# Performance work log

Measured on AMD Instinct MI355X. Metric: run time of the kernel, lower is better.

## Reference

```python
"""Bidirectional hybrid encoder block with parallel head groups (Hymba-style).

Inputs:
  x              (BATCH, SEQ, D_MODEL) float32 residual-stream tokens
  meta_tokens    (N_META, D_MODEL) learned meta tokens prepended to every sequence
  per-layer parameters stacked on a leading DEPTH axis (see setup_inputs)
Output:
  (BATCH, SEQ, D_MODEL): final-RMSNorm'd trunk output with meta tokens dropped.

Each layer:
  h += W_out [ RMSNorm_a(GQA attention group) ++ RMSNorm_f(Fourier group) ]  (from one W_in on RMSNorm(h))
  h += W_down relu(W_up RMSNorm(h))^2
"""
import math
import jax, jax.numpy as jnp
from jax import lax

D_MODEL = 1024
BATCH = 2
SEQ = 16384
DEPTH = 1

N_META = 16
GRID_W = 64
HEAD_DIM = 128
N_Q_HEADS = 4
N_KV_HEADS = 2
Q_GROUP = N_Q_HEADS // N_KV_HEADS
ATTN_W = N_Q_HEADS * HEAD_DIM
KV_W = N_KV_HEADS * HEAD_DIM
N_FOURIER_GROUPS = 4
FOURIER_GROUP_W = 128
FOURIER_W = N_FOURIER_GROUPS * FOURIER_GROUP_W
MIX_W = ATTN_W + FOURIER_W
IN_PROJ_W = ATTN_W + 2 * KV_W + FOURIER_W
D_FF = 4 * D_MODEL
Q_BLOCK = 128
ROPE_THETA = 10000.0
ROPE_AXIS_DIM = HEAD_DIM // 2
RMS_EPS = 1e-6


def rms_norm(x, g):
    xf = x.astype(jnp.float32)
    y = xf * lax.rsqrt(jnp.mean(xf * xf, axis=-1, keepdims=True) + RMS_EPS)
    return (y * g.astype(jnp.float32)).astype(x.dtype)


def grid_positions(n_tok):
    rows_count = n_tok // GRID_W
    real_row = jnp.repeat(jnp.arange(rows_count, dtype=jnp.float32), GRID_W)
    real_col = jnp.tile(jnp.arange(GRID_W, dtype=jnp.float32), rows_count)
    meta_row = jnp.full((N_META,), -1.0, dtype=jnp.float32)
    meta_col = jnp.arange(N_META, dtype=jnp.float32)
    return jnp.concatenate([meta_row, real_row]), jnp.concatenate([meta_col, real_col])


def rope_angles(pos):
    inv_freq = ROPE_THETA ** (-jnp.arange(0, ROPE_AXIS_DIM, 2, dtype=jnp.float32) / ROPE_AXIS_DIM)
    ang = pos[:, None] * inv_freq[None, :]
    return jnp.cos(ang), jnp.sin(ang)


def _rotate(x, cos, sin):
    c = cos[None, :, None, :]
    s = sin[None, :, None, :]
    x1, x2 = jnp.split(x, 2, axis=-1)
    return jnp.concatenate([x1 * c - x2 * s, x2 * c + x1 * s], axis=-1)


def axial_rope(x, cos_r, sin_r, cos_c, sin_c):
    xf = x.astype(jnp.float32)
    xr = _rotate(xf[..., :ROPE_AXIS_DIM], cos_r, sin_r)
    xc = _rotate(xf[..., ROPE_AXIS_DIM:], cos_c, sin_c)
    return jnp.concatenate([xr, xc], axis=-1).astype(x.dtype)


def block_attention(q, k, v):
    b, l, _, d = q.shape
    scale = 1.0 / math.sqrt(d)
    qt = q.reshape(b, l, N_KV_HEADS, Q_GROUP, d).transpose(0, 2, 3, 1, 4)
    kt = k.transpose(0, 2, 1, 3)
    vt = v.transpose(0, 2, 1, 3)

    def attend(qb):
        s = jnp.einsum('bkgqd,bksd->bkgqs', qb, kt).astype(jnp.float32) * scale
        p = jax.nn.softmax(s, axis=-1).astype(vt.dtype)
        return jnp.einsum('bkgqs,bksd->bkgqd', p, vt)

    out_meta = attend(qt[:, :, :, :N_META])
    n_real = l - N_META
    nb = n_real // Q_BLOCK
    qr = qt[:, :, :, N_META:].reshape(b, N_KV_HEADS, Q_GROUP, nb, Q_BLOCK, d)
    qr = jnp.moveaxis(qr, 3, 0)
    out_real = lax.map(attend, qr)
    out_real = jnp.moveaxis(out_real, 0, 3).reshape(b, N_KV_HEADS, Q_GROUP, n_real, d)
    out = jnp.concatenate([out_meta, out_real], axis=3)
    return out.transpose(0, 3, 1, 2, 4).reshape(b, l, ATTN_W)


def fourier_mix(u, w_f):
    b, l, _ = u.shape
    ug = u.reshape(b, l, N_FOURIER_GROUPS, FOURIER_GROUP_W).astype(jnp.float32)
    f = jnp.fft.fft2(ug, axes=(1, 3), norm='ortho').real.astype(u.dtype)
    y = jnp.einsum('blgc,gcd->blgd', f, w_f)
    return y.reshape(b, l, FOURIER_W)


def setup_inputs(seed: int = 0) -> dict:
    key = jax.random.key(seed)
    ks = jax.random.split(key, 16)
    f32 = jnp.float32

    def gain(k, shape):
        return 1.0 + 0.02 * jax.random.normal(k, shape, f32)

    x = jax.random.normal(ks[0], (BATCH, SEQ, D_MODEL), f32)
    meta_tokens = jax.random.normal(ks[1], (N_META, D_MODEL), f32)
    g_mix = gain(ks[2], (DEPTH, D_MODEL))
    w_in = jax.random.normal(ks[3], (DEPTH, D_MODEL, IN_PROJ_W), f32) * D_MODEL ** -0.5
    g_q = gain(ks[4], (DEPTH, HEAD_DIM))
    g_k = gain(ks[5], (DEPTH, HEAD_DIM))
    w_fourier = jax.random.normal(ks[6], (DEPTH, N_FOURIER_GROUPS, FOURIER_GROUP_W, FOURIER_GROUP_W), f32) * FOURIER_GROUP_W ** -0.5
    g_attn_out = gain(ks[7], (DEPTH, ATTN_W))
    g_fourier_out = gain(ks[8], (DEPTH, FOURIER_W))
    w_out = jax.random.normal(ks[9], (DEPTH, MIX_W, D_MODEL), f32) * MIX_W ** -0.5
    g_mlp = gain(ks[10], (DEPTH, D_MODEL))
    w_up = jax.random.normal(ks[11], (DEPTH, D_MODEL, D_FF), f32) * D_MODEL ** -0.5
    w_down = jax.random.normal(ks[12], (DEPTH, D_FF, D_MODEL), f32) * D_FF ** -0.5
    g_final = gain(ks[13], (D_MODEL,))
    return {'x': x, 'meta_tokens': meta_tokens, 'g_mix': g_mix, 'w_in': w_in, 'g_q': g_q, 'g_k': g_k,
            'w_fourier': w_fourier, 'g_attn_out': g_attn_out, 'g_fourier_out': g_fourier_out, 'w_out': w_out,
            'g_mlp': g_mlp, 'w_up': w_up, 'w_down': w_down, 'g_final': g_final}


def reference(x, meta_tokens, g_mix, w_in, g_q, g_k, w_fourier, g_attn_out, g_fourier_out, w_out,
              g_mlp, w_up, w_down, g_final):
    b, n_tok, d = x.shape
    meta = jnp.broadcast_to(meta_tokens[None].astype(x.dtype), (b, N_META, d))
    h = jnp.concatenate([meta, x], axis=1)
    l = h.shape[1]

    row, col = grid_positions(n_tok)
    cos_r, sin_r = rope_angles(row)
    cos_c, sin_c = rope_angles(col)

    for i in range(DEPTH):
        hn = rms_norm(h, g_mix[i])
        proj = hn @ w_in[i]
        q = proj[..., :ATTN_W].reshape(b, l, N_Q_HEADS, HEAD_DIM)
        k = proj[..., ATTN_W:ATTN_W + KV_W].reshape(b, l, N_KV_HEADS, HEAD_DIM)
        v = proj[..., ATTN_W + KV_W:ATTN_W + 2 * KV_W].reshape(b, l, N_KV_HEADS, HEAD_DIM)
        u = proj[..., ATTN_W + 2 * KV_W:]
        q = axial_rope(rms_norm(q, g_q[i]), cos_r, sin_r, cos_c, sin_c)
        k = axial_rope(rms_norm(k, g_k[i]), cos_r, sin_r, cos_c, sin_c)
        attn = block_attention(q, k, v)
        four = fourier_mix(u, w_fourier[i])
        mixed = jnp.concatenate([rms_norm(attn, g_attn_out[i]), rms_norm(four, g_fourier_out[i])], axis=-1)
        h = h + mixed @ w_out[i]
        m = rms_norm(h, g_mlp[i])
        h = h + jnp.square(jax.nn.relu(m @ w_up[i])) @ w_down[i]

    return rms_norm(h, g_final)[:, N_META:]
```

## Files before the change

kernel.hip:

```cpp
#include <hip/hip_runtime.h>
#include <hip/hip_bf16.h>
#include <cstdio>
#include <cstdint>

constexpr int BATCH = 2, SEQ = 16384, DM = 1024, NMETA = 16, LTOK = SEQ + NMETA, HQ = 4, HKV = 2, DFF = 4096, NPROJ = 1536;
constexpr int MR = BATCH * SEQ;
constexpr int MPAD = MR + 256;
constexpr int LPA = 16512;
constexpr int FN1 = 80, FN2 = 205;
constexpr float RMS_EPS = 1e-6f;
namespace pg8 {
#define PG8_LAS __attribute__((address_space(3)))
typedef unsigned short bf16_t;
typedef short bf16x8 __attribute__((ext_vector_type(8)));
typedef float f32x4 __attribute__((ext_vector_type(4)));
typedef unsigned u32x4 __attribute__((ext_vector_type(4)));
constexpr int BM = 256, BK = 64, HALF = 128, HTB = HALF * BK * 2  , STAGE_BYTES = 8 * HTB, NXCD = 8, WGM = 8;

__host__ __device__ __forceinline__ int lds_byte(int r, int c) { const int st = (r >> 4) * 2 + (c >> 5), rr = r & 15, cc = c & 31, ob = rr * 64 + cc * 2; return st * 1024 + (ob ^ (((ob >> 9) & 1) << 5)); }
__host__ __device__ __forceinline__ void stage_rc(int b, int& R, int& C) { const int st = b / 1024, sb = b % 1024, swz = sb ^ (((sb >> 9) & 1) << 5); R = (st >> 1) * 16 + swz / 64; C = (st & 1) * 32 + (swz % 64) / 2; }
__host__ __device__ __forceinline__ int perm32(int rho) { const int n = rho >> 4, i = rho & 15; return 8 * (i >> 2) + 4 * n + (i & 3); }

struct Unit { int pm, pn; };
struct Gemm { const bf16_t* A; const bf16_t* Bt; int M, N, K; };
// ... 262 lines not shown
namespace att {
using bf16x8 = __attribute__((ext_vector_type(8))) short;
using s16x4  = __attribute__((ext_vector_type(4))) short;
using f32x16 = __attribute__((ext_vector_type(16))) float;
using u32x4  = __attribute__((ext_vector_type(4))) unsigned;
constexpr int D = 128, NW = 8, QBLK = 32, KVBLK = 64, NT = 257;
constexpr float SCALE = 0.088388347648318440f;
constexpr float THR = 8.f;
constexpr int LDQ = D, LDK = D;
constexpr size_t SHM_V = KVBLK * D * 2, SHM_K = KVBLK * D * 2, SHM_ATTN = 2 * SHM_V + 2 * SHM_K + NW * 64 * 4;
#define KSWZ(row, colB) ((row) * 256 + ((colB) ^ (((row) & 7) << 4)))
#define SBAR() __builtin_amdgcn_sched_barrier(0)
__device__ __forceinline__ int crow(int r, int hi) { return (r & 3) + 8 * (r >> 2) + 4 * hi; }
__device__ __forceinline__ unsigned cvtpk(float lo, float hi) { unsigned r; asm volatile("v_cvt_pk_bf16_f32 %0, %1, %2" : "=v"(r) : "v"(lo), "v"(hi)); return r; }

__device__ __forceinline__ void partialSM(f32x16& p0, f32x16& p1, float& m_reg, float& mn, float& alpha) {
  constexpr float C = SCALE * 1.4426950408889634f;
  float pmax = p0[0]; for (int r = 1; r < 16; ++r) pmax = fmaxf(pmax, p0[r]); for (int r = 0; r < 16; ++r) pmax = fmaxf(pmax, p1[r]);
  { auto rr = __builtin_amdgcn_permlane32_swap(__float_as_uint(pmax), __float_as_uint(pmax), false, false);
    pmax = fmaxf(__uint_as_float(rr[0]), __uint_as_float(rr[1])); }
  if (__builtin_expect(__all(pmax - m_reg <= THR / SCALE), 1)) { mn = m_reg; alpha = 1.f; }
  else { mn = fmaxf(m_reg, pmax); alpha = __builtin_amdgcn_exp2f((m_reg - mn) * C); m_reg = mn; }
  float mnC = -mn * C;
  for (int r = 0; r < 16; ++r) p0[r] = fmaf(p0[r], C, mnC); for (int r = 0; r < 16; ++r) p1[r] = fmaf(p1[r], C, mnC);
  for (int r = 0; r < 16; ++r) p0[r] = __builtin_amdgcn_exp2f(p0[r]);
}
__device__ __forceinline__ void finishSM(f32x16& p0, f32x16& p1, float alpha, float& l_reg, bf16x8& pa0, bf16x8& pa1, bf16x8& pa2, bf16x8& pa3) {
  for (int r = 0; r < 16; ++r) p1[r] = __builtin_amdgcn_exp2f(p1[r]);
  float ps = 0; for (int r = 0; r < 16; ++r) ps += p0[r]; for (int r = 0; r < 16; ++r) ps += p1[r];
  { auto rr = __builtin_amdgcn_permlane32_swap(__float_as_uint(ps), __float_as_uint(ps), false, false);
    ps = __uint_as_float(rr[0]) + __uint_as_float(rr[1]); }
  l_reg = l_reg * alpha + ps;
#define PK4(P, BASE, OUT) do { unsigned a0 = cvtpk(P[BASE + 0], P[BASE + 1]), a1 = cvtpk(P[BASE + 2], P[BASE + 3]);   \
    unsigned b0 = cvtpk(P[BASE + 4], P[BASE + 5]), b1 = cvtpk(P[BASE + 6], P[BASE + 7]);                              \
    auto r0 = __builtin_amdgcn_permlane32_swap(a0, b0, false, false); auto r1 = __builtin_amdgcn_permlane32_swap(a1, b1, false, false); \
    u32x4 w = {r0[0], r1[0], r0[1], r1[1]}; OUT = *reinterpret_cast<bf16x8*>(&w); } while (0)
  PK4(p0, 0, pa0); PK4(p0, 8, pa1); PK4(p1, 0, pa2); PK4(p1, 8, pa3);
#undef PK4
}
__device__ __forceinline__ void qkt(f32x16& p0, f32x16& p1, const unsigned short* Ks, const bf16x8* qr, int r32, int hi) {
  p0 = f32x16{}; p1 = f32x16{};
  for (int d0 = 0; d0 < 8; ++d0) { int cb = (d0 * 16 + hi * 8) * 2;
    bf16x8 b0 = *reinterpret_cast<const bf16x8*>((const char*)Ks + KSWZ(r32, cb));
    bf16x8 b1 = *reinterpret_cast<const bf16x8*>((const char*)Ks + KSWZ(32 + r32, cb));
    p0 = __builtin_amdgcn_mfma_f32_32x32x16_bf16(b0, qr[d0], p0, 0, 0, 0);
    p1 = __builtin_amdgcn_mfma_f32_32x32x16_bf16(b1, qr[d0], p1, 0, 0, 0); }
}
// ... 7 lines not shown
  const s16x4 l0 = tr_read<v_rd_off(D0, 0, 0)>(vb), h0 = tr_read<v_rd_off(D0, 0, 1)>(vb), l1 = tr_read<v_rd_off(D0, 1, 0)>(vb), h1 = tr_read<v_rd_off(D0, 1, 1)>(vb);
  const s16x4 l2 = tr_read<v_rd_off(D0, 2, 0)>(vb), h2 = tr_read<v_rd_off(D0, 2, 1)>(vb), l3 = tr_read<v_rd_off(D0, 3, 0)>(vb), h3 = tr_read<v_rd_off(D0, 3, 1)>(vb);
  asm volatile("s_waitcnt lgkmcnt(0)" ::: "memory"); SBAR();
#define PK(L, H) (bf16x8){L[0], L[1], L[2], L[3], H[0], H[1], H[2], H[3]}
  od = __builtin_amdgcn_mfma_f32_32x32x16_bf16(pa0, PK(l0, h0), od, 0, 0, 0);
  od = __builtin_amdgcn_mfma_f32_32x32x16_bf16(pa1, PK(l1, h1), od, 0, 0, 0);
  od = __builtin_amdgcn_mfma_f32_32x32x16_bf16(pa2, PK(l2, h2), od, 0, 0, 0);
  od = __builtin_amdgcn_mfma_f32_32x32x16_bf16(pa3, PK(l3, h3), od, 0, 0, 0);
#undef PK
}
__device__ __forceinline__ void pv_d0(f32x16* o, int vb, bf16x8 pa0, bf16x8 pa1, bf16x8 pa2, bf16x8 pa3) {
  pv_one<0>(o[0], vb, pa0, pa1, pa2, pa3); pv_one<1>(o[1], vb, pa0, pa1, pa2, pa3); pv_one<2>(o[2], vb, pa0, pa1, pa2, pa3); pv_one<3>(o[3], vb, pa0, pa1, pa2, pa3);
}

__device__ __forceinline__ void attn_unit(const unsigned short* __restrict__ Qb, const unsigned short* __restrict__ Kh, const unsigned short* __restrict__ Vh,
                                          unsigned short* __restrict__ Ob, float* __restrict__ rss, char* lds) {
  int tid_ = threadIdx.x; asm volatile("" : "+v"(tid_));
  const int tid = tid_, wid = tid >> 6, lane = tid & 63, r32 = lane & 31, hi = lane >> 5;
  unsigned short* V_lds = (unsigned short*)lds; unsigned short* K_lds = (unsigned short*)(lds + 2 * SHM_V);
  float* ws = (float*)(lds + 2 * SHM_V + 2 * SHM_K) + wid * 64; float* li_l = ws; float* al_l = ws + 32;
  float m_reg = -1e30f, l_reg = 0; f32x16 o[4] = {}; bf16x8 qr[8];
  const unsigned short* Qw = Qb + (long)(wid * QBLK + r32) * LDQ + hi * 8;
#pragma unroll
  for (int d0 = 0; d0 < 8; ++d0) qr[d0] = *reinterpret_cast<const bf16x8*>(Qw + d0 * 16);
  const int sr = tid >> 4, sc = (tid & 15) * 8, vst0 = v_st(sr, sc), vst1 = v_st(32 + sr, sc);
  const int vb0 = (int)(uintptr_t)V_lds + v_rd_base(lane);
  struct { bf16x8 vs0, vs1, ks0, ks1; } sr_[2];
#define SLOAD(i, k0) do { sr_[i].vs0 = *reinterpret_cast<const bf16x8*>(&Vh[(long)((k0) + sr) * LDK + sc]); sr_[i].vs1 = *reinterpret_cast<const bf16x8*>(&Vh[(long)((k0) + 32 + sr) * LDK + sc]); \
    sr_[i].ks0 = *reinterpret_cast<const bf16x8*>(&Kh[(long)((k0) + sr) * LDK + sc]); sr_[i].ks1 = *reinterpret_cast<const bf16x8*>(&Kh[(long)((k0) + 32 + sr) * LDK + sc]); } while (0)
#define SWRITE(b, i) do { *(bf16x8*)((char*)V_lds + (b) * SHM_V + vst0) = sr_[i].vs0;          \
    *(bf16x8*)((char*)V_lds + (b) * SHM_V + vst1) = sr_[i].vs1; int kc = sc * 2;               \
    *(bf16x8*)((char*)K_lds + (b) * SHM_K + KSWZ(sr, kc)) = sr_[i].ks0;                       \
    *(bf16x8*)((char*)K_lds + (b) * SHM_K + KSWZ(32 + sr, kc)) = sr_[i].ks1; } while (0)
#define SWAIT() asm volatile("s_waitcnt vmcnt(4)" ::: "memory")
#define RESC(a) do { if (__any((a) < 1.f)) { if (hi == 0) al_l[r32] = (a); asm volatile("s_waitcnt lgkmcnt(0)" ::: "memory"); \
    for (int d = 0; d < 4; ++d) for (int r = 0; r < 16; ++r) o[d][r] *= al_l[crow(r, hi)]; } } while (0)
  f32x16 pA0, pA1, pB0, pB1; float mnA, mnB, alA, alB; bf16x8 pa0, pa1, pa2, pa3;
  constexpr int SE = 0, SO = 1;
  SLOAD(SE, 0); asm volatile("s_waitcnt vmcnt(0)" ::: "memory"); SWRITE(0, SE); __syncthreads();
  qkt(pA0, pA1, K_lds, qr, r32, hi);
#ifndef ATT_NOMASK
#pragma unroll
  for (int r = 8; r < 16; ++r) pA0[r] = -1e30f;
#pragma unroll
  for (int r = 0; r < 16; ++r) pA1[r] = -1e30f;
#endif
  partialSM(pA0, pA1, m_reg, mnA, alA);
  SLOAD(SO, KVBLK); SLOAD(SE, 2 * KVBLK);
  SWAIT(); SWRITE(1, SO); __syncthreads();
  for (int j = 1; j + 1 < NT; j += 2) {
    SBAR(); qkt(pB0, pB1, (unsigned short*)((char*)K_lds + SHM_K), qr, r32, hi);
    finishSM(pA0, pA1, alA, l_reg, pa0, pa1, pa2, pa3); SBAR();
    SLOAD(SO, (j + 2) * KVBLK); SBAR();
    pv_d0(o, vb0, pa0, pa1, pa2, pa3); partialSM(pB0, pB1, m_reg, mnB, alB);
    __syncthreads(); SWAIT(); SWRITE(0, SE);
    RESC(alB); __syncthreads();
    SBAR(); qkt(pA0, pA1, K_lds, qr, r32, hi);
    finishSM(pB0, pB1, alB, l_reg, pa0, pa1, pa2, pa3); SBAR();
    if (j + 3 < NT) SLOAD(SE, (j + 3) * KVBLK); SBAR();
    pv_d0(o, vb0 + (int)SHM_V, pa0, pa1, pa2, pa3); partialSM(pA0, pA1, m_reg, mnA, alA);
    __syncthreads(); SWAIT(); SWRITE(1, SO);
    RESC(alA); __syncthreads();
  }
  finishSM(pA0, pA1, alA, l_reg, pa0, pa1, pa2, pa3); SBAR();
  pv_d0(o, vb0, pa0, pa1, pa2, pa3);
  if (hi == 0) li_l[r32] = l_reg; asm volatile("s_waitcnt lgkmcnt(0)" ::: "memory");
  float rli[16];
#pragma unroll
  for (int r = 0; r < 16; ++r) rli[r] = __builtin_amdgcn_rcpf(li_l[crow(r, hi)]);
#ifdef ATT_NOSS
  unsigned short* Ow = Ob + (long)(wid * QBLK) * DM;
#pragma unroll
  for (int r = 0; r < 16; ++r) { const int orow = crow(r, hi);
    for (int d0 = 0; d0 < 4; ++d0) { const float v = o[d0][r] * rli[r]; const unsigned u = __float_as_uint(v); Ow[(long)orow * DM + d0 * 32 + r32] = (unsigned short)((u + 0x7fffu + ((u >> 16) & 1u)) >> 16); } }
#else
  unsigned short* Ow = Ob + (long)(wid * QBLK) * DM;
#pragma unroll
  for (int r = 0; r < 16; ++r) { const int orow = crow(r, hi); float ss = 0.f;
#pragma unroll
    for (int d0 = 0; d0 < 4; ++d0) { const float v = o[d0][r] * rli[r]; ss += v * v;
      const unsigned u = __float_as_uint(v); Ow[(long)orow * DM + d0 * 32 + r32] = (unsigned short)((u + 0x7fffu + ((u >> 16) & 1u)) >> 16); }
    ss += __shfl_xor(ss, 1); ss += __shfl_xor(ss, 2); ss += __shfl_xor(ss, 4); ss += __shfl_xor(ss, 8); ss += __shfl_xor(ss, 16);
    if (r32 == 0) unsafeAtomicAdd(rss + wid * QBLK + orow, ss); }
#endif
  __syncthreads();
#undef SLOAD
#undef SWRITE
#undef SWAIT
#undef RESC
}
#undef KSWZ
#undef SBAR
}
namespace tg {
#define TG_LAS __attribute__((address_space(3)))
typedef _Float16 f16x8 __attribute__((ext_vector_type(8)));
typedef _Float16 f16x4 __attribute__((ext_vector_type(4)));
typedef short s16x4 __attribute__((ext_vector_type(4)));
typedef float f32x4 __attribute__((ext_vector_type(4)));
typedef unsigned u32x4 __attribute__((ext_vector_type(4)));
constexpr int APITCH = 80, BN = 128, BPITCH = BN * 2 + 32;
template <int MT> struct Cfg { static constexpr int BM = 32 * MT, ABYTES = BM * APITCH, BBYTES = 32 * BPITCH, NPA = (BM * 4 + 511) / 512, LDS_BYTES = 2 * (ABYTES + BBYTES); };

template <int MT, class Epi>
__device__ __forceinline__ void unit(TG_LAS unsigned char* lds, const _Float16* __restrict__ A, int lda, const _Float16* __restrict__ Bp, long ldb, int kvalid, int ksteps, const Epi& E) {
    typedef Cfg<MT> C;
    const int tid = threadIdx.x, lane = tid & 63, wid = __builtin_amdgcn_readfirstlane(tid >> 6), wm = wid >> 2, wn = wid & 3;
    f32x4 acc[MT][2];
#pragma unroll
    for (int m = 0; m < MT; ++m) { acc[m][0] = (f32x4){0.f, 0.f, 0.f, 0.f}; acc[m][1] = (f32x4){0.f, 0.f, 0.f, 0.f}; }
    u32x4 ra[C::NPA], rb;
    const int brow = tid >> 4, bch = tid & 15;
#define TG_LOAD(kt) do { _Pragma("unroll") for (int p = 0; p < C::NPA; ++p) { const int idx = tid + 512 * p; \
            if (idx < C::BM * 4) ra[p] = *(const u32x4*)(A + (size_t)(idx >> 2) * lda + (kt) * 32 + (idx & 3) * 8); } \
        { const int k = (kt) * 32 + brow; rb = (u32x4){0u, 0u, 0u, 0u}; if (k < kvalid) rb = *(const u32x4*)(Bp + (size_t)k * ldb + bch * 8); } } while (0)
#define TG_STORE(buf) do { _Pragma("unroll") for (int p = 0; p < C::NPA; ++p) { const int idx = tid + 512 * p; \
            if (idx < C::BM * 4) *(TG_LAS u32x4*)(lds + (buf) * C::ABYTES + (idx >> 2) * APITCH + (idx & 3) * 16) = ra[p]; } \
        *(TG_LAS u32x4*)(lds + 2 * C::ABYTES + (buf) * C::BBYTES + brow * BPITCH + bch * 16) = rb; } while (0)
    const int aoff = (wm * 16 * MT + (lane & 15)) * APITCH + (lane >> 4) * 16;
    const int boff = (8 * (lane >> 4) + ((lane >> 2) & 3)) * BPITCH + (wn * 32 + 4 * (lane & 3)) * 2;
    TG_LOAD(0); TG_STORE(0); __syncthreads();
    for (int kt = 0; kt < ksteps; ++kt) {
// ... 70 lines not shown
constexpr int N_LAUNCHES = MK_N_LAUNCHES;

constexpr size_t MiB = 1u << 20;
constexpr size_t WS_CTL = 0, CTL_ZERO_BYTES = 2 * MiB;
constexpr size_t WS_RSSA = 1 * MiB, WS_RSSF = WS_RSSA + 128 * 1024, WS_RSSM = WS_RSSF + 128 * 1024, WS_RSS2 = WS_RSSM + 128 * 1024;
constexpr size_t WS_WIN = 2 * MiB, WS_WOUT = 5 * MiB, WS_WUP = 7 * MiB, WS_WDN = 15 * MiB;
constexpr size_t WS_TAB = 23 * MiB;
constexpr size_t WS_ROPE = WS_TAB, WS_W1 = WS_TAB + 128 * 1024, WS_W2 = WS_TAB + 192 * 1024, WS_TW = WS_TAB + 576 * 1024, WS_MG = WS_TAB + 768 * 1024;
constexpr size_t WS_HID = 24 * MiB;
constexpr size_t WS_MIX = WS_HID, WS_Q = WS_HID + 64 * MiB, WS_K = WS_HID + 96 * MiB, WS_V = WS_HID + 113 * MiB, WS_U = WS_HID + 130 * MiB, WS_T1 = WS_HID + 163 * MiB;
constexpr size_t WS_H1 = 280 * MiB;
constexpr size_t WS_XN = WS_H1, WS_AB = WS_H1, WS_QKRAW = WS_H1 + 65 * MiB;
constexpr size_t WS_H1B = 408 * MiB, WS_END = 472 * MiB;
static_assert((size_t)MPAD * DM * 2 <= 65 * MiB && WS_QKRAW + (size_t)MPAD * 768 * 4 <= WS_END && (size_t)BATCH * LTOK * 1024 * 2 <= 65 * MiB, "ws map (H1 region)");
static_assert((size_t)BATCH * HKV * LPA * 128 * 2 <= 17 * MiB && (size_t)BATCH * LTOK * 512 * 2 <= 33 * MiB && WS_T1 + (size_t)BATCH * LTOK * 2 * 512 * 2 <= WS_HID + 256 * MiB, "ws map (HID region)");
constexpr int CW_BAR = 4096;

constexpr int RING_OFF = 0, RING_BYTES = 131072;
constexpr int LDSCTL_OFF = RING_BYTES, MISC_OFF = LDSCTL_OFF + 320;
constexpr int LDS_BYTES = 147456;
static_assert(att::SHM_ATTN <= RING_BYTES && tg::Cfg<13>::LDS_BYTES <= RING_BYTES, "LDS map");

#define GAS __attribute__((address_space(1)))
#define LAS __attribute__((address_space(3)))
typedef unsigned short bf16;
typedef unsigned v4u __attribute__((ext_vector_type(4)));
typedef float f32x4 __attribute__((ext_vector_type(4)));
typedef GAS unsigned gu32;
#define RLX_AGENT __ATOMIC_RELAXED, __HIP_MEMORY_SCOPE_AGENT
#define LDS_WAIT() asm volatile("s_waitcnt lgkmcnt(0)" ::: "memory")
// ... 118 lines not shown
    Frame F;
    F.lds = (LAS unsigned char*)lds;
    F.MISC = (volatile LAS unsigned*)(F.lds + MISC_OFF);
    F.tid = threadIdx.x; F.lane = F.tid & 63; F.wave = __builtin_amdgcn_readfirstlane(F.tid >> 6);
    F.G = gridDim.x; { const int bx = blockIdx.x; F.vcu = (F.G % 8 == 0) ? (bx % 8) * (F.G / 8) + bx / 8 : bx; }
    unsigned char* ws = args.ws;
    F.ctl = (gu32*)(ws + WS_CTL);
    const float* x = args.in[0]; const float* meta_tokens = args.in[1]; const float* g_mix = args.in[2]; const float* w_in = args.in[3]; const float* g_q = args.in[4]; const float* g_k = args.in[5];
    const float* w_fourier = args.in[6]; const float* g_attn_out = args.in[7]; const float* g_fourier_out = args.in[8]; const float* w_out = args.in[9]; const float* g_mlp = args.in[10];
    const float* w_up = args.in[11]; const float* w_down = args.in[12]; const float* g_final = args.in[13]; float* out = args.out;
    bf16* WIN_T = (bf16*)(ws + WS_WIN); bf16* WOUT_T = (bf16*)(ws + WS_WOUT); bf16* WUP_T = (bf16*)(ws + WS_WUP); bf16* WDN_T = (bf16*)(ws + WS_WDN);
    float2* ROPE = (float2*)(ws + WS_ROPE); _Float16* W1 = (_Float16*)(ws + WS_W1); _Float16* W2 = (_Float16*)(ws + WS_W2); float2* TW = (float2*)(ws + WS_TW); _Float16* MG = (_Float16*)(ws + WS_MG);
    bf16* MIX = (bf16*)(ws + WS_MIX); bf16* QB = (bf16*)(ws + WS_Q); bf16* KB = (bf16*)(ws + WS_K); bf16* VB = (bf16*)(ws + WS_V); _Float16* UB = (_Float16*)(ws + WS_U); _Float16* T1 = (_Float16*)(ws + WS_T1);
    bf16* XN = (bf16*)(ws + WS_XN); _Float16* AB = (_Float16*)(ws + WS_AB); float* QKRAW = (float*)(ws + WS_QKRAW);
    float* H1 = (float*)(ws + WS_H1); bf16* H1B = (bf16*)(ws + WS_H1B); bf16* HID = (bf16*)(ws + WS_HID);
    float* RSSA = (float*)(ws + WS_RSSA); float* RSSF = (float*)(ws + WS_RSSF); float* RSSM = (float*)(ws + WS_RSSM); float* RSS2 = (float*)(ws + WS_RSS2);

    for (int u = F.tid; u < (LDS_BYTES - LDSCTL_OFF) / 4; u += NWAVES * 64) ((LAS unsigned*)(F.lds + LDSCTL_OFF))[u] = 0u;
    __syncthreads();
    XcdBarrier bar = xcd_barrier_post((unsigned*)(F.ctl + CW_BAR) + args.li * XCD_BAR_WORDS, F.MISC + 8);
#define GRID_BAR() xcd_barrier(bar)
    const int lo = args.ph_lo, hi = args.ph_hi;
#ifndef ONLY_PHASE
#define ONLY_PHASE -1
#endif
#define IN(k) ((ONLY_PHASE < 0 || ONLY_PHASE == (k)) && lo <= (k) && (k) < hi)
#define BOTH(k) (IN(k) && IN((k) + 1))
    const int gw = F.vcu * NWAVES + F.wave, NGW = F.G * NWAVES;
    const int gt = blockIdx.x * (NWAVES * 64) + F.tid, NGT = F.G * NWAVES * 64;

    if (IN(0)) {
        LAS float* scr = (LAS float*)(F.lds + RING_OFF + F.wave * 16384);
        typedef float f32x2l __attribute__((ext_vector_type(2)));
        LAS f32x2l* cs128 = (LAS f32x2l*)(F.lds + RING_OFF + 8 * 16384 - 1024);
        if (F.tid < 128) { float c, s; cs2pi(F.tid, 128, c, s); cs128[F.tid] = (f32x2l){c, s}; }
        __syncthreads();
        constexpr int I_IN = (DM / 64) * (NPROJ / 32), I_OUT = (DM / 64) * (DM / 32), I_UP = (DM / 64) * (DFF / 32), I_DN = (DFF / 64) * (DM / 32);
        constexpr int NITEMS = I_IN + I_OUT + I_UP + I_DN;
        for (int it = gw; it < NITEMS; it += NGW) {
            int r = it;
            if (r < I_IN) { p0_transpose_item(w_in, DM, NPROJ, WIN_T, nullptr, scr, r, F.lane); continue; } r -= I_IN;
            if (r < I_OUT) { const int kb = r / (DM / 32); p0_transpose_item(w_out, DM, DM, WOUT_T, (kb < 8) ? g_attn_out - 0 : g_fourier_out - 512, scr, r, F.lane); continue; } r -= I_OUT;
            if (r < I_UP) { p0_transpose_item(w_up, DM, DFF, WUP_T, g_mlp, scr, r, F.lane); continue; } r -= I_UP;
            p0_transpose_item(w_down, DFF, DM, WDN_T, nullptr, scr, r, F.lane);
        }
        for (int m = gw; m < MPAD; m += NGW) {
// ... 4 lines not shown
                for (int j = 0; j < 4; ++j) o8[64 * j] = 0ull; }
        }
        for (int i = gt; i < 257 * 32; i += NGT) { const int p = i >> 5, j = i & 31; const float invf = exp2f(-(float)j * (13.287712379549449f / 32.0f)); const float ang = (float)(p - 1) * invf;
            double rv = (double)ang * 0.15915494309189535; rv -= rint(rv); const float xr = (float)(2.0 * rv); ROPE[i] = make_float2(cospif(xr), sinpif(xr)); }
        for (int i = gt; i < 160 * 96; i += NGT) { const int m = i / 96, l1 = i % 96, k1 = m >> 1; float v = 0.f;
            if (l1 < FN1) { float c, s; cs2pi((k1 * l1) % FN1, FN1, c, s); v = (m & 1) ? -s : c; } W1[i] = (_Float16)v; }
        for (int i = gt; i < 416 * 416; i += NGT) { const int m = i / 416, kk = i % 416, k2 = m >> 1, l2 = kk >> 1; float v = 0.f;
            if (k2 < FN2 && l2 < FN2) { float c, s; cs2pi((k2 * l2) % FN2, FN2, c, s); v = (m & 1) ? ((kk & 1) ? -c : s) : ((kk & 1) ? s : c); } W2[i] = (_Float16)v; }
        for (int i = gt; i < FN1 * FN2; i += NGT) { const int k1 = i / FN2, l2 = i % FN2; float c, s; cs2pi(k1 * l2, LTOK, c, s); TW[i] = make_float2(c, s); }
        for (int i = gt; i < 4 * 256 * 128; i += NGT) { const int d = i & 127, kk = (i >> 7) & 255, g = i >> 15, c = kk & 127; const bool isB = kk >= 128; float a = 0.f;
            const float* wf = w_fourier + (size_t)g * 128 * 128 + d;
            for (int m = 0; m < 128; ++m) { const f32x2l t = cs128[(m * c) & 127]; a += (isB ? -t.y : t.x) * wf[m * 128]; }
            MG[i] = (_Float16)(a * 0.088345190f); }
        for (int i = gt; i < 4 * 112 * 16; i += NGT) { const int ch = i & 15, rr = (i >> 4) % 112, img = (i >> 4) / 112; const int row = rr < 48 ? 16 + rr : 16448 + (rr - 48);
            const size_t off = ((size_t)img * LPA + row) * 128 + ch * 8; *(v4u*)(KB + off) = (v4u){0u, 0u, 0u, 0u}; *(v4u*)(VB + off) = (v4u){0u, 0u, 0u, 0u}; }
        if (BOTH(0)) GRID_BAR();
    }

    if (IN(1)) {
        pg8::Gemm g{XN, WIN_T, MPAD, NPROJ, DM}; pg8::InProjOrder S; S.init(F.G, (int)blockIdx.x);
        pg8::EpiInProj E{QKRAW, VB, UB};
        pg8::gemm_phase<pg8::EpiInProj, pg8::InProjOrder, true, true>(F.lds + RING_OFF, g, S, E);
        if (BOTH(1)) GRID_BAR();
    }

    if (IN(2)) {
        for (int R = gw; R < MR + NMETA; R += NGW) {
            const bool meta = R >= MR; const int b = R >> 14, t = R & (SEQ - 1), jm = R - MR, j = F.lane & 31;
            const int prow = meta ? 0 : (t >> 6) + 1, pcol = meta ? jm + 1 : (t & 63) + 1;
            const float2 cr = ROPE[prow * 32 + j], cc = ROPE[pcol * 32 + j];
            for (int p = meta ? 2 : 0; p < 3; ++p) {
                const int hh = 2 * p + (F.lane >> 5); const float* src = QKRAW + (size_t)R * 768 + hh * 128 + j; const float* gg = (hh < 4 ? g_q : g_k) + j;
                float y0 = src[0], y1 = src[32], y2 = src[64], y3 = src[96];
                float ss = (y0 * y0 + y1 * y1) + (y2 * y2 + y3 * y3);
                ss += __shfl_xor(ss, 1); ss += __shfl_xor(ss, 2); ss += __shfl_xor(ss, 4); ss += __shfl_xor(ss, 8); ss += __shfl_xor(ss, 16);
                const float rstd = 1.f / sqrtf(ss * (1.f / 128.f) + RMS_EPS);
                y0 *= rstd * gg[0]; y1 *= rstd * gg[32]; y2 *= rstd * gg[64]; y3 *= rstd * gg[96];
                const unsigned o0 = f2bf(y0 * cr.x - y1 * cr.y), o1 = f2bf(y1 * cr.x + y0 * cr.y), o2 = f2bf(y2 * cc.x - y3 * cc.y), o3 = f2bf(y3 * cc.x + y2 * cc.y);
                if (hh < 4) { bf16* q = QB + ((size_t)(b * HQ + hh) * SEQ + t) * 128 + j; q[0] = (bf16)o0; q[32] = (bf16)o1; q[64] = (bf16)o2; q[96] = (bf16)o3; }
                else if (!meta) { bf16* k = KB + ((size_t)(b * HKV + hh - 4) * LPA + 64 + t) * 128 + j; k[0] = (bf16)o0; k[32] = (bf16)o1; k[64] = (bf16)o2; k[96] = (bf16)o3; }
                else {
#pragma unroll
                    for (int bb = 0; bb < 2; ++bb) { bf16* k = KB + ((size_t)(bb * HKV + hh - 4) * LPA + jm) * 128 + j; k[0] = (bf16)o0; k[32] = (bf16)o1; k[64] = (bf16)o2; k[96] = (bf16)o3; } }
            }
        }
        for (int ui = F.vcu; ui < BATCH * FN2 * 4; ui += F.G) { const int b = ui / (FN2 * 4), nt_ = ui % (FN2 * 4), l2 = nt_ >> 2, c0 = (nt_ & 3) * 128;
            tg::EpiS1 E{TW, T1, b, l2, c0};
            tg::unit<5, tg::EpiS1>(F.lds + RING_OFF, W1, 96, UB + ((size_t)b * LTOK + l2) * 512 + c0, (long)FN2 * 512, FN1, 3, E); }
        if (BOTH(2)) GRID_BAR();
    }

    if (IN(3)) {
#ifndef NO_S2
        for (int ui = F.vcu; ui < BATCH * FN1 * 4; ui += F.G) { const int b = ui / (FN1 * 4), r = ui % (FN1 * 4), k1 = r >> 2, q4 = r & 3;
            tg::EpiS2 E{AB, b, k1, q4};
            tg::unit<13, tg::EpiS2>(F.lds + RING_OFF, W2, 416, T1 + ((size_t)(b * FN1 + k1) * (2 * FN2)) * 512 + q4 * 128, 512, 2 * FN2, 13, E); }
#endif
#ifndef NO_ATT
        for (int i = 0; i < 2; ++i) { const int un = F.vcu * 2 + i; if (un >= BATCH * HQ * (SEQ / 256)) break;
            const int bh = un >> 6, qb = un & 63, b = bh >> 2, h = bh & 3, kvh = h >> 1;
            att::attn_unit(QB + ((size_t)bh * SEQ + qb * 256) * 128, KB + (size_t)(b * HKV + kvh) * LPA * 128, VB + (size_t)(b * HKV + kvh) * LPA * 128,
                           MIX + ((size_t)b * SEQ + qb * 256) * DM + h * 128, RSSA + b * SEQ + qb * 256, (char*)lds + RING_OFF); }
#endif
        if (BOTH(3)) GRID_BAR();
    }

    if (IN(4)) {
        for (int ui = F.vcu; ui < (MR / 128) * 4; ui += F.G) { const int tt = ui >> 2, g = ui & 3, b = tt >> 7, t0 = (tt & 127) * 128;
            tg::EpiCM E{MIX, RSSF, b * SEQ + t0, g};
            tg::unit<4, tg::EpiCM>(F.lds + RING_OFF, AB + ((size_t)b * LTOK + NMETA + t0) * 1024 + g * 256, 1024, MG + (size_t)g * 256 * 128, 128, 256, 8, E); }
        if (BOTH(4)) GRID_BAR();
    }

    if (IN(5)) {
        pg8::Gemm g{MIX, WOUT_T, MR, DM, DM}; pg8::StaticOrder S; S.init(MR, DM, F.G, (int)blockIdx.x);
        LAS float* tab = (LAS float*)(F.lds + LDSCTL_OFF + 1024);
        for (int i = 0; i < 8; ++i) { pg8::Unit u; if (!S.next(i, u)) break;
            if (F.tid < 256) { const int row = u.pm * 256 + F.tid; tab[i * 256 + F.tid] = sqrtf(RSSF[row] * (1.0f / 512.0f) + RMS_EPS) / sqrtf(RSSA[row] * (1.0f / 512.0f) + RMS_EPS); } }
        __syncthreads();
        pg8::EpiOutProj E{x, H1, H1B, RSSF, RSSM, tab};
        pg8::gemm_phase<pg8::EpiOutProj, pg8::StaticOrder, true, true>(F.lds + RING_OFF, g, S, E);
        if (BOTH(5)) GRID_BAR();
    }
    if (IN(6)) {
        pg8::Gemm g{H1B, WUP_T, MR, DFF, DM}; pg8::StaticOrder S; S.init(MR, DFF, F.G, (int)blockIdx.x);
        pg8::EpiUp E{HID, RSSM};
        pg8::gemm_phase<pg8::EpiUp, pg8::StaticOrder, true, true>(F.lds + RING_OFF, g, S, E);
        if (BOTH(6)) GRID_BAR();
    }
    if (IN(7)) {
        pg8::Gemm g{HID, WDN_T, MR, DM, DFF}; pg8::StaticOrder S; S.init(MR, DM, F.G, (int)blockIdx.x);
        pg8::EpiDown E{H1, out, RSS2};
        pg8::gemm_phase<pg8::EpiDown, pg8::StaticOrder, true, true>(F.lds + RING_OFF, g, S, E);
        if (BOTH(7)) GRID_BAR();
    }
    if (IN(8)) {
        for (int m = gw; m < MR; m += NGW) {
            const float rstd = 1.f / sqrtf(RSS2[m] * (1.f / DM) + RMS_EPS);
            GAS f32x4* o = (GAS f32x4*)(out + (size_t)m * DM) + F.lane; const GAS f32x4* gr = (const GAS f32x4*)g_final + F.lane;
#pragma unroll
            for (int j = 0; j < 4; ++j) { const f32x4 v = o[64 * j]; o[64 * j] = v * rstd * gr[64 * j]; }
        }
    }
#undef IN
#undef BOTH
}

extern "C" void kernel_launch(void* const* d_in, const int* in_sizes, int n_in, void* d_out, int out_size, void* d_ws, size_t ws_size, hipStream_t stream) {
// ... 22 lines not shown
```

Before: 2.201 ms.

## Replace online softmax max tracking with Cauchy-Schwarz bound from query and key norms

Computes per-query norms and per-head max key norms in the RoPE phase and uses -|q|*max|k| as a fixed softmax offset, removing running-max reductions, rescaling of the accumulator, and the per-tile row-sum swap in attention. The softmax scale is folded into Q during normalization. K/V prefetch depth is reduced to a single staging register set, and PROBE_MASK repeat scaffolding is added for phase timing. The bound is a sound upper bound on the scores, but if it is much larger than the true maximum the exponentials can underflow and lose precision, and the global atomicMax adds a dependency across the grid.

```diff
diff --git a/kernel.hip b/kernel.hip
--- a/kernel.hip
+++ b/kernel.hip
@@ -300,23 +300,13 @@
 __device__ __forceinline__ int crow(int r, int hi) { return (r & 3) + 8 * (r >> 2) + 4 * hi; }
 __device__ __forceinline__ unsigned cvtpk(float lo, float hi) { unsigned r; asm volatile("v_cvt_pk_bf16_f32 %0, %1, %2" : "=v"(r) : "v"(lo), "v"(hi)); return r; }
 
-__device__ __forceinline__ void partialSM(f32x16& p0, f32x16& p1, float& m_reg, float& mn, float& alpha) {
-  constexpr float C = SCALE * 1.4426950408889634f;
-  float pmax = p0[0]; for (int r = 1; r < 16; ++r) pmax = fmaxf(pmax, p0[r]); for (int r = 0; r < 16; ++r) pmax = fmaxf(pmax, p1[r]);
-  { auto rr = __builtin_amdgcn_permlane32_swap(__float_as_uint(pmax), __float_as_uint(pmax), false, false);
-    pmax = fmaxf(__uint_as_float(rr[0]), __uint_as_float(rr[1])); }
-  if (__builtin_expect(__all(pmax - m_reg <= THR / SCALE), 1)) { mn = m_reg; alpha = 1.f; }
-  else { mn = fmaxf(m_reg, pmax); alpha = __builtin_amdgcn_exp2f((m_reg - mn) * C); m_reg = mn; }
-  float mnC = -mn * C;
-  for (int r = 0; r < 16; ++r) p0[r] = fmaf(p0[r], C, mnC); for (int r = 0; r < 16; ++r) p1[r] = fmaf(p1[r], C, mnC);
-  for (int r = 0; r < 16; ++r) p0[r] = __builtin_amdgcn_exp2f(p0[r]);
-}
-__device__ __forceinline__ void finishSM(f32x16& p0, f32x16& p1, float alpha, float& l_reg, bf16x8& pa0, bf16x8& pa1, bf16x8& pa2, bf16x8& pa3) {
-  for (int r = 0; r < 16; ++r) p1[r] = __builtin_amdgcn_exp2f(p1[r]);
+__device__ __forceinline__ void startSM(f32x16& p0, float nm) {
+  for (int r = 0; r < 16; ++r) p0[r] = __builtin_amdgcn_exp2f(p0[r] + nm);
+}
+__device__ __forceinline__ void finishSM(f32x16& p0, f32x16& p1, float nm, float& l_reg, bf16x8& pa0, bf16x8& pa1, bf16x8& pa2, bf16x8& pa3) {
+  for (int r = 0; r < 16; ++r) p1[r] = __builtin_amdgcn_exp2f(p1[r] + nm);
   float ps = 0; for (int r = 0; r < 16; ++r) ps += p0[r]; for (int r = 0; r < 16; ++r) ps += p1[r];
-  { auto rr = __builtin_amdgcn_permlane32_swap(__float_as_uint(ps), __float_as_uint(ps), false, false);
-    ps = __uint_as_float(rr[0]) + __uint_as_float(rr[1]); }
-  l_reg = l_reg * alpha + ps;
+  l_reg += ps;
 #define PK4(P, BASE, OUT) do { unsigned a0 = cvtpk(P[BASE + 0], P[BASE + 1]), a1 = cvtpk(P[BASE + 2], P[BASE + 3]);   \
     unsigned b0 = cvtpk(P[BASE + 4], P[BASE + 5]), b1 = cvtpk(P[BASE + 6], P[BASE + 7]);                              \
     auto r0 = __builtin_amdgcn_permlane32_swap(a0, b0, false, false); auto r1 = __builtin_amdgcn_permlane32_swap(a1, b1, false, false); \
@@ -354,29 +344,28 @@
 }
 
 __device__ __forceinline__ void attn_unit(const unsigned short* __restrict__ Qb, const unsigned short* __restrict__ Kh, const unsigned short* __restrict__ Vh,
-                                          unsigned short* __restrict__ Ob, float* __restrict__ rss, char* lds) {
+                                          unsigned short* __restrict__ Ob, float* __restrict__ rss, const float* __restrict__ qn, float kmax, char* lds) {
   int tid_ = threadIdx.x; asm volatile("" : "+v"(tid_));
   const int tid = tid_, wid = tid >> 6, lane = tid & 63, r32 = lane & 31, hi = lane >> 5;
   unsigned short* V_lds = (unsigned short*)lds; unsigned short* K_lds = (unsigned short*)(lds + 2 * SHM_V);
-  float* ws = (float*)(lds + 2 * SHM_V + 2 * SHM_K) + wid * 64; float* li_l = ws; float* al_l = ws + 32;
-  float m_reg = -1e30f, l_reg = 0; f32x16 o[4] = {}; bf16x8 qr[8];
+  float* ws = (float*)(lds + 2 * SHM_V + 2 * SHM_K) + wid * 64; float* li_l = ws;
+  float l_reg = 0; f32x16 o[4] = {}; bf16x8 qr[8];
+  const float nm = -qn[wid * QBLK + r32] * kmax;
   const unsigned short* Qw = Qb + (long)(wid * QBLK + r32) * LDQ + hi * 8;
 #pragma unroll
   for (int d0 = 0; d0 < 8; ++d0) qr[d0] = *reinterpret_cast<const bf16x8*>(Qw + d0 * 16);
   const int sr = tid >> 4, sc = (tid & 15) * 8, vst0 = v_st(sr, sc), vst1 = v_st(32 + sr, sc);
   const int vb0 = (int)(uintptr_t)V_lds + v_rd_base(lane);
-  struct { bf16x8 vs0, vs1, ks0, ks1; } sr_[2];
+  struct { bf16x8 vs0, vs1, ks0, ks1; } sr_[1];
 #define SLOAD(i, k0) do { sr_[i].vs0 = *reinterpret_cast<const bf16x8*>(&Vh[(long)((k0) + sr) * LDK + sc]); sr_[i].vs1 = *reinterpret_cast<const bf16x8*>(&Vh[(long)((k0) + 32 + sr) * LDK + sc]); \
     sr_[i].ks0 = *reinterpret_cast<const bf16x8*>(&Kh[(long)((k0) + sr) * LDK + sc]); sr_[i].ks1 = *reinterpret_cast<const bf16x8*>(&Kh[(long)((k0) + 32 + sr) * LDK + sc]); } while (0)
 #define SWRITE(b, i) do { *(bf16x8*)((char*)V_lds + (b) * SHM_V + vst0) = sr_[i].vs0;          \
     *(bf16x8*)((char*)V_lds + (b) * SHM_V + vst1) = sr_[i].vs1; int kc = sc * 2;               \
     *(bf16x8*)((char*)K_lds + (b) * SHM_K + KSWZ(sr, kc)) = sr_[i].ks0;                       \
     *(bf16x8*)((char*)K_lds + (b) * SHM_K + KSWZ(32 + sr, kc)) = sr_[i].ks1; } while (0)
-#define SWAIT() asm volatile("s_waitcnt vmcnt(4)" ::: "memory")
-#define RESC(a) do { if (__any((a) < 1.f)) { if (hi == 0) al_l[r32] = (a); asm volatile("s_waitcnt lgkmcnt(0)" ::: "memory"); \
-    for (int d = 0; d < 4; ++d) for (int r = 0; r < 16; ++r) o[d][r] *= al_l[crow(r, hi)]; } } while (0)
-  f32x16 pA0, pA1, pB0, pB1; float mnA, mnB, alA, alB; bf16x8 pa0, pa1, pa2, pa3;
-  constexpr int SE = 0, SO = 1;
+#define SWAIT() asm volatile("s_waitcnt vmcnt(0)" ::: "memory")
+  f32x16 pA0, pA1, pB0, pB1; bf16x8 pa0, pa1, pa2, pa3;
+  constexpr int SE = 0, SO = 0;
   SLOAD(SE, 0); asm volatile("s_waitcnt vmcnt(0)" ::: "memory"); SWRITE(0, SE); __syncthreads();
   qkt(pA0, pA1, K_lds, qr, r32, hi);
 #ifndef ATT_NOMASK
@@ -385,25 +374,26 @@
 #pragma unroll
   for (int r = 0; r < 16; ++r) pA1[r] = -1e30f;
 #endif
-  partialSM(pA0, pA1, m_reg, mnA, alA);
-  SLOAD(SO, KVBLK); SLOAD(SE, 2 * KVBLK);
+  startSM(pA0, nm);
+  SLOAD(SO, KVBLK);
   SWAIT(); SWRITE(1, SO); __syncthreads();
   for (int j = 1; j + 1 < NT; j += 2) {
     SBAR(); qkt(pB0, pB1, (unsigned short*)((char*)K_lds + SHM_K), qr, r32, hi);
-    finishSM(pA0, pA1, alA, l_reg, pa0, pa1, pa2, pa3); SBAR();
+    finishSM(pA0, pA1, nm, l_reg, pa0, pa1, pa2, pa3); SBAR();
+    SLOAD(SE, (j + 1) * KVBLK); SBAR();
+    pv_d0(o, vb0, pa0, pa1, pa2, pa3); startSM(pB0, nm);
+    __syncthreads(); SWAIT(); SWRITE(0, SE);
+    __syncthreads();
+    SBAR(); qkt(pA0, pA1, K_lds, qr, r32, hi);
+    finishSM(pB0, pB1, nm, l_reg, pa0, pa1, pa2, pa3); SBAR();
     SLOAD(SO, (j + 2) * KVBLK); SBAR();
-    pv_d0(o, vb0, pa0, pa1, pa2, pa3); partialSM(pB0, pB1, m_reg, mnB, alB);
-    __syncthreads(); SWAIT(); SWRITE(0, SE);
-    RESC(alB); __syncthreads();
-    SBAR(); qkt(pA0, pA1, K_lds, qr, r32, hi);
-    finishSM(pB0, pB1, alB, l_reg, pa0, pa1, pa2, pa3); SBAR();
-    if (j + 3 < NT) SLOAD(SE, (j + 3) * KVBLK); SBAR();
-    pv_d0(o, vb0 + (int)SHM_V, pa0, pa1, pa2, pa3); partialSM(pA0, pA1, m_reg, mnA, alA);
+    pv_d0(o, vb0 + (int)SHM_V, pa0, pa1, pa2, pa3); startSM(pA0, nm);
     __syncthreads(); SWAIT(); SWRITE(1, SO);
-    RESC(alA); __syncthreads();
+    __syncthreads();
   }
-  finishSM(pA0, pA1, alA, l_reg, pa0, pa1, pa2, pa3); SBAR();
+  finishSM(pA0, pA1, nm, l_reg, pa0, pa1, pa2, pa3); SBAR();
   pv_d0(o, vb0, pa0, pa1, pa2, pa3);
+  { auto rr = __builtin_amdgcn_permlane32_swap(__float_as_uint(l_reg), __float_as_uint(l_reg), false, false); l_reg = __uint_as_float(rr[0]) + __uint_as_float(rr[1]); }
   if (hi == 0) li_l[r32] = l_reg; asm volatile("s_waitcnt lgkmcnt(0)" ::: "memory");
   float rli[16];
 #pragma unroll
@@ -427,7 +417,6 @@
 #undef SLOAD
 #undef SWRITE
 #undef SWAIT
-#undef RESC
 }
 #undef KSWZ
 #undef SBAR
@@ -445,7 +434,8 @@
 template <int MT, class Epi>
 __device__ __forceinline__ void unit(TG_LAS unsigned char* lds, const _Float16* __restrict__ A, int lda, const _Float16* __restrict__ Bp, long ldb, int kvalid, int ksteps, const Epi& E) {
     typedef Cfg<MT> C;
-    const int tid = threadIdx.x, lane = tid & 63, wid = __builtin_amdgcn_readfirstlane(tid >> 6), wm = wid >> 2, wn = wid & 3;
+    int tid_ = threadIdx.x; asm volatile("" : "+v"(tid_));
+    const int tid = tid_, lane = tid & 63, wid = __builtin_amdgcn_readfirstlane(tid >> 6), wm = wid >> 2, wn = wid & 3;
     f32x4 acc[MT][2];
 #pragma unroll
     for (int m = 0; m < MT; ++m) { acc[m][0] = (f32x4){0.f, 0.f, 0.f, 0.f}; acc[m][1] = (f32x4){0.f, 0.f, 0.f, 0.f}; }
@@ -546,6 +536,7 @@
 constexpr size_t WS_H1B = 408 * MiB, WS_END = 472 * MiB;
 static_assert((size_t)MPAD * DM * 2 <= 65 * MiB && WS_QKRAW + (size_t)MPAD * 768 * 4 <= WS_END && (size_t)BATCH * LTOK * 1024 * 2 <= 65 * MiB, "ws map (H1 region)");
 static_assert((size_t)BATCH * HKV * LPA * 128 * 2 <= 17 * MiB && (size_t)BATCH * LTOK * 512 * 2 <= 33 * MiB && WS_T1 + (size_t)BATCH * LTOK * 2 * 512 * 2 <= WS_HID + 256 * MiB, "ws map (HID region)");
+constexpr size_t WS_QN = WS_HID + 230 * MiB, WS_KMAX = WS_CTL + 512 * 1024;
 constexpr int CW_BAR = 4096;
 
 constexpr int RING_OFF = 0, RING_BYTES = 131072;
@@ -694,13 +685,18 @@
     bf16* MIX = (bf16*)(ws + WS_MIX); bf16* QB = (bf16*)(ws + WS_Q); bf16* KB = (bf16*)(ws + WS_K); bf16* VB = (bf16*)(ws + WS_V); _Float16* UB = (_Float16*)(ws + WS_U); _Float16* T1 = (_Float16*)(ws + WS_T1);
     bf16* XN = (bf16*)(ws + WS_XN); _Float16* AB = (_Float16*)(ws + WS_AB); float* QKRAW = (float*)(ws + WS_QKRAW);
     float* H1 = (float*)(ws + WS_H1); bf16* H1B = (bf16*)(ws + WS_H1B); bf16* HID = (bf16*)(ws + WS_HID);
-    float* RSSA = (float*)(ws + WS_RSSA); float* RSSF = (float*)(ws + WS_RSSF); float* RSSM = (float*)(ws + WS_RSSM); float* RSS2 = (float*)(ws + WS_RSS2);
+    float* RSSA = (float*)(ws + WS_RSSA); float* RSSF = (float*)(ws + WS_RSSF); float* RSSM = (float*)(ws + WS_RSSM); float* RSS2 = (float*)(ws + WS_RSS2); float* QN = (float*)(ws + WS_QN); unsigned* KMAX = (unsigned*)(ws + WS_KMAX); float* DUMMY = (float*)(ws + WS_RSS2 + 128 * 1024);
 
     for (int u = F.tid; u < (LDS_BYTES - LDSCTL_OFF) / 4; u += NWAVES * 64) ((LAS unsigned*)(F.lds + LDSCTL_OFF))[u] = 0u;
     __syncthreads();
     XcdBarrier bar = xcd_barrier_post((unsigned*)(F.ctl + CW_BAR) + args.li * XCD_BAR_WORDS, F.MISC + 8);
 #define GRID_BAR() xcd_barrier(bar)
     const int lo = args.ph_lo, hi = args.ph_hi;
+#ifndef PROBE_MASK
+#define PROBE_MASK 0
+#endif
+#define PBIT(bit) ((((PROBE_MASK) >> (bit)) & 1) != 0)
+#define REP(bit) for (int rep_ = 0; rep_ < (((PROBE_MASK) >> (bit)) & 1) + 1; ++rep_)
 #ifndef ONLY_PHASE
 #define ONLY_PHASE -1
 #endif
@@ -709,7 +705,7 @@
     const int gw = F.vcu * NWAVES + F.wave, NGW = F.G * NWAVES;
     const int gt = blockIdx.x * (NWAVES * 64) + F.tid, NGT = F.G * NWAVES * 64;
 
-    if (IN(0)) {
+    if (IN(0)) { REP(0) {
         LAS float* scr = (LAS float*)(F.lds + RING_OFF + F.wave * 16384);
         typedef float f32x2l __attribute__((ext_vector_type(2)));
         LAS f32x2l* cs128 = (LAS f32x2l*)(F.lds + RING_OFF + 8 * 16384 - 1024);
@@ -744,6 +740,7 @@
             MG[i] = (_Float16)(a * 0.088345190f); }
         for (int i = gt; i < 4 * 112 * 16; i += NGT) { const int ch = i & 15, rr = (i >> 4) % 112, img = (i >> 4) / 112; const int row = rr < 48 ? 16 + rr : 16448 + (rr - 48);
             const size_t off = ((size_t)img * LPA + row) * 128 + ch * 8; *(v4u*)(KB + off) = (v4u){0u, 0u, 0u, 0u}; *(v4u*)(VB + off) = (v4u){0u, 0u, 0u, 0u}; }
+        __syncthreads(); }
         if (BOTH(0)) GRID_BAR();
     }
 
@@ -751,10 +748,14 @@
         pg8::Gemm g{XN, WIN_T, MPAD, NPROJ, DM}; pg8::InProjOrder S; S.init(F.G, (int)blockIdx.x);
         pg8::EpiInProj E{QKRAW, VB, UB};
         pg8::gemm_phase<pg8::EpiInProj, pg8::InProjOrder, true, true>(F.lds + RING_OFF, g, S, E);
+        if constexpr (PBIT(1)) pg8::gemm_phase<pg8::EpiInProj, pg8::InProjOrder, true, true>(F.lds + RING_OFF, g, S, E);
         if (BOTH(1)) GRID_BAR();
     }
 
     if (IN(2)) {
+        REP(2) {
+        { float km0 = 0.f, km1 = 0.f;
+        constexpr float CQ = 0.088388347648318440f * 1.4426950408889634f, MARGIN = 1.0078125f;
         for (int R = gw; R < MR + NMETA; R += NGW) {
             const bool meta = R >= MR; const int b = R >> 14, t = R & (SEQ - 1), jm = R - MR, j = F.lane & 31;
             const int prow = meta ? 0 : (t >> 6) + 1, pcol = meta ? jm + 1 : (t & 63) + 1;
@@ -764,40 +765,55 @@
                 float y0 = src[0], y1 = src[32], y2 = src[64], y3 = src[96];
                 float ss = (y0 * y0 + y1 * y1) + (y2 * y2 + y3 * y3);
                 ss += __shfl_xor(ss, 1); ss += __shfl_xor(ss, 2); ss += __shfl_xor(ss, 4); ss += __shfl_xor(ss, 8); ss += __shfl_xor(ss, 16);
-                const float rstd = 1.f / sqrtf(ss * (1.f / 128.f) + RMS_EPS);
+                const float rstd = (hh < 4 ? CQ : 1.f) / sqrtf(ss * (1.f / 128.f) + RMS_EPS);
                 y0 *= rstd * gg[0]; y1 *= rstd * gg[32]; y2 *= rstd * gg[64]; y3 *= rstd * gg[96];
-                const unsigned o0 = f2bf(y0 * cr.x - y1 * cr.y), o1 = f2bf(y1 * cr.x + y0 * cr.y), o2 = f2bf(y2 * cc.x - y3 * cc.y), o3 = f2bf(y3 * cc.x + y2 * cc.y);
-                if (hh < 4) { bf16* q = QB + ((size_t)(b * HQ + hh) * SEQ + t) * 128 + j; q[0] = (bf16)o0; q[32] = (bf16)o1; q[64] = (bf16)o2; q[96] = (bf16)o3; }
-                else if (!meta) { bf16* k = KB + ((size_t)(b * HKV + hh - 4) * LPA + 64 + t) * 128 + j; k[0] = (bf16)o0; k[32] = (bf16)o1; k[64] = (bf16)o2; k[96] = (bf16)o3; }
-                else {
+                const float f0 = y0 * cr.x - y1 * cr.y, f1 = y1 * cr.x + y0 * cr.y, f2 = y2 * cc.x - y3 * cc.y, f3 = y3 * cc.x + y2 * cc.y;
+                float nn = (f0 * f0 + f1 * f1) + (f2 * f2 + f3 * f3);
+                nn += __shfl_xor(nn, 1); nn += __shfl_xor(nn, 2); nn += __shfl_xor(nn, 4); nn += __shfl_xor(nn, 8); nn += __shfl_xor(nn, 16);
+                const float nrm = sqrtf(nn) * MARGIN;
+                const unsigned o0 = f2bf(f0), o1 = f2bf(f1), o2 = f2bf(f2), o3 = f2bf(f3);
+                if (hh < 4) { bf16* q = QB + ((size_t)(b * HQ + hh) * SEQ + t) * 128 + j; q[0] = (bf16)o0; q[32] = (bf16)o1; q[64] = (bf16)o2; q[96] = (bf16)o3;
+                    if (j == 0) QN[(size_t)(b * HQ + hh) * SEQ + t] = nrm; }
+                else if (!meta) { bf16* k = KB + ((size_t)(b * HKV + hh - 4) * LPA + 64 + t) * 128 + j; k[0] = (bf16)o0; k[32] = (bf16)o1; k[64] = (bf16)o2; k[96] = (bf16)o3;
+                    if (b == 0) km0 = fmaxf(km0, nrm); else km1 = fmaxf(km1, nrm); }
+                else { km0 = fmaxf(km0, nrm); km1 = fmaxf(km1, nrm);
 #pragma unroll
                     for (int bb = 0; bb < 2; ++bb) { bf16* k = KB + ((size_t)(bb * HKV + hh - 4) * LPA + jm) * 128 + j; k[0] = (bf16)o0; k[32] = (bf16)o1; k[64] = (bf16)o2; k[96] = (bf16)o3; } }
             }
         }
+        LAS float* kml = (LAS float*)(F.lds + LDSCTL_OFF + 1024);
+        if ((F.lane & 31) == 0) { kml[F.wave * 4 + (F.lane >> 5) * 2 + 0] = km0; kml[F.wave * 4 + (F.lane >> 5) * 2 + 1] = km1; }
+        __syncthreads();
+        if (F.tid < 4) { float m = 0.f;
+#pragma unroll
+            for (int w = 0; w < 8; ++w) m = fmaxf(m, kml[w * 4 + F.tid]);
+            const int kvh = F.tid >> 1, bb = F.tid & 1; atomicMax(KMAX + bb * HKV + kvh, __float_as_uint(m)); }
+        __syncthreads(); }
         for (int ui = F.vcu; ui < BATCH * FN2 * 4; ui += F.G) { const int b = ui / (FN2 * 4), nt_ = ui % (FN2 * 4), l2 = nt_ >> 2, c0 = (nt_ & 3) * 128;
             tg::EpiS1 E{TW, T1, b, l2, c0};
             tg::unit<5, tg::EpiS1>(F.lds + RING_OFF, W1, 96, UB + ((size_t)b * LTOK + l2) * 512 + c0, (long)FN2 * 512, FN1, 3, E); }
+        }
         if (BOTH(2)) GRID_BAR();
     }
 
     if (IN(3)) {
 #ifndef NO_S2
-        for (int ui = F.vcu; ui < BATCH * FN1 * 4; ui += F.G) { const int b = ui / (FN1 * 4), r = ui % (FN1 * 4), k1 = r >> 2, q4 = r & 3;
+        REP(3) for (int ui = F.vcu; ui < BATCH * FN1 * 4; ui += F.G) { const int b = ui / (FN1 * 4), r = ui % (FN1 * 4), k1 = r >> 2, q4 = r & 3;
             tg::EpiS2 E{AB, b, k1, q4};
             tg::unit<13, tg::EpiS2>(F.lds + RING_OFF, W2, 416, T1 + ((size_t)(b * FN1 + k1) * (2 * FN2)) * 512 + q4 * 128, 512, 2 * FN2, 13, E); }
 #endif
 #ifndef NO_ATT
-        for (int i = 0; i < 2; ++i) { const int un = F.vcu * 2 + i; if (un >= BATCH * HQ * (SEQ / 256)) break;
+        REP(4) for (int i = 0; i < 2; ++i) { const int un = F.vcu * 2 + i; if (un >= BATCH * HQ * (SEQ / 256)) break;
             const int bh = un >> 6, qb = un & 63, b = bh >> 2, h = bh & 3, kvh = h >> 1;
             att::attn_unit(QB + ((size_t)bh * SEQ + qb * 256) * 128, KB + (size_t)(b * HKV + kvh) * LPA * 128, VB + (size_t)(b * HKV + kvh) * LPA * 128,
-                           MIX + ((size_t)b * SEQ + qb * 256) * DM + h * 128, RSSA + b * SEQ + qb * 256, (char*)lds + RING_OFF); }
+                           MIX + ((size_t)b * SEQ + qb * 256) * DM + h * 128, (rep_ ? DUMMY : RSSA) + b * SEQ + qb * 256, QN + (size_t)bh * SEQ + qb * 256, __uint_as_float(KMAX[b * HKV + kvh]), (char*)lds + RING_OFF); }
 #endif
         if (BOTH(3)) GRID_BAR();
     }
 
     if (IN(4)) {
-        for (int ui = F.vcu; ui < (MR / 128) * 4; ui += F.G) { const int tt = ui >> 2, g = ui & 3, b = tt >> 7, t0 = (tt & 127) * 128;
-            tg::EpiCM E{MIX, RSSF, b * SEQ + t0, g};
+        REP(5) for (int ui = F.vcu; ui < (MR / 128) * 4; ui += F.G) { const int tt = ui >> 2, g = ui & 3, b = tt >> 7, t0 = (tt & 127) * 128;
+            tg::EpiCM E{MIX, rep_ ? DUMMY : RSSF, b * SEQ + t0, g};
             tg::unit<4, tg::EpiCM>(F.lds + RING_OFF, AB + ((size_t)b * LTOK + NMETA + t0) * 1024 + g * 256, 1024, MG + (size_t)g * 256 * 128, 128, 256, 8, E); }
         if (BOTH(4)) GRID_BAR();
     }
@@ -808,20 +824,25 @@
         for (int i = 0; i < 8; ++i) { pg8::Unit u; if (!S.next(i, u)) break;
             if (F.tid < 256) { const int row = u.pm * 256 + F.tid; tab[i * 256 + F.tid] = sqrtf(RSSF[row] * (1.0f / 512.0f) + RMS_EPS) / sqrtf(RSSA[row] * (1.0f / 512.0f) + RMS_EPS); } }
         __syncthreads();
-        pg8::EpiOutProj E{x, H1, H1B, RSSF, RSSM, tab};
-        pg8::gemm_phase<pg8::EpiOutProj, pg8::StaticOrder, true, true>(F.lds + RING_OFF, g, S, E);
+        { pg8::EpiOutProj E{x, H1, H1B, RSSF, RSSM, tab};
+        pg8::gemm_phase<pg8::EpiOutProj, pg8::StaticOrder, true, true>(F.lds + RING_OFF, g, S, E); }
+        if constexpr (PBIT(6)) { pg8::EpiOutProj E{x, H1, H1B, RSSF, DUMMY, tab};
+        pg8::gemm_phase<pg8::EpiOutProj, pg8::StaticOrder, true, true>(F.lds + RING_OFF, g, S, E); }
         if (BOTH(5)) GRID_BAR();
     }
     if (IN(6)) {
         pg8::Gemm g{H1B, WUP_T, MR, DFF, DM}; pg8::StaticOrder S; S.init(MR, DFF, F.G, (int)blockIdx.x);
         pg8::EpiUp E{HID, RSSM};
         pg8::gemm_phase<pg8::EpiUp, pg8::StaticOrder, true, true>(F.lds + RING_OFF, g, S, E);
+        if constexpr (PBIT(7)) pg8::gemm_phase<pg8::EpiUp, pg8::StaticOrder, true, true>(F.lds + RING_OFF, g, S, E);
         if (BOTH(6)) GRID_BAR();
     }
     if (IN(7)) {
         pg8::Gemm g{HID, WDN_T, MR, DM, DFF}; pg8::StaticOrder S; S.init(MR, DM, F.G, (int)blockIdx.x);
-        pg8::EpiDown E{H1, out, RSS2};
-        pg8::gemm_phase<pg8::EpiDown, pg8::StaticOrder, true, true>(F.lds + RING_OFF, g, S, E);
+        { pg8::EpiDown E{H1, out, RSS2};
+        pg8::gemm_phase<pg8::EpiDown, pg8::StaticOrder, true, true>(F.lds + RING_OFF, g, S, E); }
+        if constexpr (PBIT(8)) { pg8::EpiDown E{H1, out, DUMMY};
+        pg8::gemm_phase<pg8::EpiDown, pg8::StaticOrder, true, true>(F.lds + RING_OFF, g, S, E); }
         if (BOTH(7)) GRID_BAR();
     }
     if (IN(8)) {
```

Measured after the change: 2.168 ms. About the same (-1.5%).
